# Optimization experiments

Measured on AMD Instinct MI355X. Metric: run time of the kernel, lower is better.

The kernel has to match this reference:

```python
import math
import jax, jax.numpy as jnp
from jax import lax


D_MODEL = 1024
BATCH = 8
SEQ = 2048
DEPTH = 1
DEC_BATCH = 16
DEC_SEQ = 64
PAST_LEN = 4096

PLE_DIM = 256
SB_WIDTH = D_MODEL // 2
SB_HEAD_DIM = 64
SB_HEADS = SB_WIDTH // SB_HEAD_DIM
SB_BLOCK = 128
SSM_WIDTH = D_MODEL // 2
SSM_GROUP = 16
SSM_GROUPS = SSM_WIDTH // SSM_GROUP
SSM_STATE = 64
D_FF = -(-8 * D_MODEL // (3 * 256)) * 256
IN_WIDTH = 3 * SB_WIDTH + SSM_WIDTH + 2 * D_MODEL
RMS_EPS = 1e-6


def _rmsnorm(x, gain):
    xf = x.astype(jnp.float32)
    y = xf * lax.rsqrt(jnp.mean(xf * xf, axis=-1, keepdims=True) + RMS_EPS)
    return (y * gain.astype(jnp.float32)).astype(x.dtype)


def _sb_block(qb, start, k, v, q_offset):
    z = jnp.einsum('bqhd,bkhd->bhqk', qb, k) * (SB_HEAD_DIM ** -0.5)
    t_pos = q_offset + start + jnp.arange(qb.shape[1])
    s_pos = jnp.arange(k.shape[1])
    visible = s_pos[None, :] < t_pos[:, None]
    log_keep = jnp.where(visible, jax.nn.log_sigmoid(-z), 0.0)
    after = lax.cumsum(log_keep, axis=3, reverse=True) - log_keep
    w = jnp.where(visible, jnp.exp(jax.nn.log_sigmoid(z) + after), 0.0)
    return jnp.einsum('bhqk,bkhd->bqhd', w, v)


def _stick_breaking(q, k, v, q_offset):
    bsz, lq = q.shape[0], q.shape[1]
    blk = min(SB_BLOCK, lq)
    nb = lq // blk
    qf = q.astype(jnp.float32).reshape(bsz, nb, blk, SB_HEADS, SB_HEAD_DIM)
    qf = jnp.moveaxis(qf, 1, 0)
    kf = k.astype(jnp.float32)
    vf = v.astype(jnp.float32)
    starts = jnp.arange(nb) * blk
    out = lax.map(lambda a: _sb_block(a[0], a[1], kf, vf, q_offset), (qf, starts))
    return jnp.moveaxis(out, 0, 1).reshape(bsz, lq, SB_HEADS, SB_HEAD_DIM)


def _s5(u, s_re0, s_im0, a_re, a_im, log_dt, b_re, b_im, c_re, c_im, d, w_glu):
    bsz, L, _ = u.shape
    uf = u.astype(jnp.float32).reshape(bsz, L, SSM_GROUPS, SSM_GROUP)
    a_re = a_re.astype(jnp.float32)
    a_im = a_im.astype(jnp.float32)
    dt = jnp.exp(log_dt.astype(jnp.float32))[:, None]
    mag = jnp.exp(a_re * dt)
    lb_re = mag * jnp.cos(a_im * dt)
    lb_im = mag * jnp.sin(a_im * dt)
    den = a_re * a_re + a_im * a_im
    nr, ni = lb_re - 1.0, lb_im
    f_re = (nr * a_re + ni * a_im) / den
    f_im = (ni * a_re - nr * a_im) / den
    b_re = b_re.astype(jnp.float32)
    b_im = b_im.astype(jnp.float32)
    bb_re = f_re[:, :, None] * b_re - f_im[:, :, None] * b_im
    bb_im = f_re[:, :, None] * b_im + f_im[:, :, None] * b_re
    bu_re = jnp.einsum('gpc,btgc->btgp', bb_re, uf)
    bu_im = jnp.einsum('gpc,btgc->btgp', bb_im, uf)
    s_re0 = s_re0.astype(jnp.float32)
    s_im0 = s_im0.astype(jnp.float32)
    bu_re = bu_re.at[:, 0].add(lb_re * s_re0 - lb_im * s_im0)
    bu_im = bu_im.at[:, 0].add(lb_re * s_im0 + lb_im * s_re0)
    ar = jnp.broadcast_to(lb_re, bu_re.shape)
    ai = jnp.broadcast_to(lb_im, bu_im.shape)

    def combine(e1, e2):
        ar1, ai1, br1, bi1 = e1
        ar2, ai2, br2, bi2 = e2
        return (ar2 * ar1 - ai2 * ai1,
                ar2 * ai1 + ai2 * ar1,
                ar2 * br1 - ai2 * bi1 + br2,
                ar2 * bi1 + ai2 * br1 + bi2)

    _, _, s_re, s_im = lax.associative_scan(combine, (ar, ai, bu_re, bu_im), axis=1)
    y = (jnp.einsum('gcp,btgp->btgc', c_re.astype(jnp.float32), s_re)
         - jnp.einsum('gcp,btgp->btgc', c_im.astype(jnp.float32), s_im)
         + d.astype(jnp.float32).reshape(SSM_GROUPS, SSM_GROUP) * uf)
    y = jax.nn.gelu(y.reshape(bsz, L, SSM_WIDTH))
    y = y * jax.nn.sigmoid(y @ w_glu.astype(jnp.float32))
    return y.astype(u.dtype), s_re[:, -1], s_im[:, -1]


def _layer(x, p, k_past, v_past, s_re0, s_im0, W):
    bsz, L, _ = x.shape
    h = _rmsnorm(x, W['norm_mix_pre'])
    proj = h @ W['w_in']
    q, k, v, u, g_attn, g_ssm = jnp.split(
        proj, [SB_WIDTH, 2 * SB_WIDTH, 3 * SB_WIDTH, 3 * SB_WIDTH + SSM_WIDTH,
               3 * SB_WIDTH + SSM_WIDTH + D_MODEL], axis=-1)
    q = q.reshape(bsz, L, SB_HEADS, SB_HEAD_DIM)
    k = k.reshape(bsz, L, SB_HEADS, SB_HEAD_DIM)
    v = v.reshape(bsz, L, SB_HEADS, SB_HEAD_DIM)
    if k_past is None:
        k_all, v_all, q_offset = k, v, 0
    else:
        k_all = jnp.concatenate([k_past, k.astype(k_past.dtype)], axis=1)
        v_all = jnp.concatenate([v_past, v.astype(v_past.dtype)], axis=1)
        q_offset = k_past.shape[1]
    o_attn = _stick_breaking(q, k_all, v_all, q_offset).reshape(bsz, L, SB_WIDTH).astype(x.dtype)
    o_ssm, s_re, s_im = _s5(u, s_re0, s_im0, W['ssm_a_re'], W['ssm_a_im'], W['ssm_log_dt'],
                            W['ssm_b_re'], W['ssm_b_im'], W['ssm_c_re'], W['ssm_c_im'],
                            W['ssm_d'], W['w_glu'])
    merged = (jax.nn.sigmoid(g_attn) * (o_attn @ W['w_branch_attn'])
              + jax.nn.sigmoid(g_ssm) * (o_ssm @ W['w_branch_ssm']))
    x = x + _rmsnorm(merged @ W['w_out'], W['norm_mix_post'])
    f = _rmsnorm(x, W['norm_ffn_pre'])
    f = (jax.nn.silu(f @ W['w_ffn_gate']) * (f @ W['w_ffn_up'])) @ W['w_ffn_down']
    x = x + _rmsnorm(f, W['norm_ffn_post'])
    gate = jax.nn.sigmoid(_rmsnorm(x, W['norm_ple_pre']) @ W['w_ple_gate'])
    pe = gate * (p @ W['w_ple_proj'])
    x = x + _rmsnorm(pe, W['norm_ple_post'])
    return x, k, v, s_re, s_im


def setup_inputs(seed: int = 0) -> dict:
    key = jax.random.key(seed)
    ks = iter(jax.random.split(key, 40))
    f32 = jnp.float32

    def nrm(shape, fan_in):
        return jax.random.normal(next(ks), shape, f32) * (fan_in ** -0.5)

    def gain(shape):
        return 1.0 + 0.05 * jax.random.normal(next(ks), shape, f32)

    a_im_base = math.pi * jnp.arange(SSM_STATE, dtype=f32)
    return {
        'x_prompt': jax.random.normal(next(ks), (BATCH, SEQ, D_MODEL), f32),
        'x_sample': jax.random.normal(next(ks), (DEC_BATCH, DEC_SEQ, D_MODEL), f32),
        'cache_k': jax.random.normal(next(ks), (DEPTH, DEC_BATCH, PAST_LEN, SB_HEADS, SB_HEAD_DIM), f32),
        'cache_v': jax.random.normal(next(ks), (DEPTH, DEC_BATCH, PAST_LEN, SB_HEADS, SB_HEAD_DIM), f32),
        'state_ssm_re': 0.3 * jax.random.normal(next(ks), (DEPTH, DEC_BATCH, SSM_GROUPS, SSM_STATE), f32),
        'state_ssm_im': 0.3 * jax.random.normal(next(ks), (DEPTH, DEC_BATCH, SSM_GROUPS, SSM_STATE), f32),
        'p_prompt': jax.random.normal(next(ks), (DEPTH, BATCH, SEQ, PLE_DIM), f32),
        'p_sample': jax.random.normal(next(ks), (DEPTH, DEC_BATCH, DEC_SEQ, PLE_DIM), f32),
        'norm_mix_pre': gain((DEPTH, D_MODEL)),
        'norm_mix_post': gain((DEPTH, D_MODEL)),
        'w_in': nrm((DEPTH, D_MODEL, IN_WIDTH), D_MODEL),
        'ssm_a_re': -0.5 + 0.01 * jax.random.normal(next(ks), (DEPTH, SSM_GROUPS, SSM_STATE), f32),
        'ssm_a_im': a_im_base + 0.01 * jax.random.normal(next(ks), (DEPTH, SSM_GROUPS, SSM_STATE), f32),
        'ssm_log_dt': jax.random.uniform(next(ks), (DEPTH, SSM_GROUPS), f32,
                                         minval=math.log(1e-3), maxval=math.log(1e-1)),
        'ssm_b_re': nrm((DEPTH, SSM_GROUPS, SSM_STATE, SSM_GROUP), SSM_GROUP),
        'ssm_b_im': nrm((DEPTH, SSM_GROUPS, SSM_STATE, SSM_GROUP), SSM_GROUP),
        'ssm_c_re': nrm((DEPTH, SSM_GROUPS, SSM_GROUP, SSM_STATE), SSM_STATE),
        'ssm_c_im': nrm((DEPTH, SSM_GROUPS, SSM_GROUP, SSM_STATE), SSM_STATE),
        'ssm_d': jax.random.normal(next(ks), (DEPTH, SSM_WIDTH), f32),
        'w_glu': nrm((DEPTH, SSM_WIDTH, SSM_WIDTH), SSM_WIDTH),
        'w_branch_attn': nrm((DEPTH, SB_WIDTH, D_MODEL), SB_WIDTH),
        'w_branch_ssm': nrm((DEPTH, SSM_WIDTH, D_MODEL), SSM_WIDTH),
        'w_out': nrm((DEPTH, D_MODEL, D_MODEL), D_MODEL),
        'norm_ffn_pre': gain((DEPTH, D_MODEL)),
        'norm_ffn_post': gain((DEPTH, D_MODEL)),
        'w_ffn_gate': nrm((DEPTH, D_MODEL, D_FF), D_MODEL),
        'w_ffn_up': nrm((DEPTH, D_MODEL, D_FF), D_MODEL),
        'w_ffn_down': nrm((DEPTH, D_FF, D_MODEL), D_FF),
        'norm_ple_pre': gain((DEPTH, D_MODEL)),
        'norm_ple_post': gain((DEPTH, D_MODEL)),
        'w_ple_gate': nrm((DEPTH, D_MODEL, D_MODEL), D_MODEL),
        'w_ple_proj': nrm((DEPTH, PLE_DIM, D_MODEL), PLE_DIM),
    }


def reference(x_prompt, x_sample, cache_k, cache_v, state_ssm_re, state_ssm_im, p_prompt, p_sample,
              norm_mix_pre, norm_mix_post, w_in, ssm_a_re, ssm_a_im, ssm_log_dt, ssm_b_re, ssm_b_im,
              ssm_c_re, ssm_c_im, ssm_d, w_glu, w_branch_attn, w_branch_ssm, w_out,
              norm_ffn_pre, norm_ffn_post, w_ffn_gate, w_ffn_up, w_ffn_down,
              norm_ple_pre, norm_ple_post, w_ple_gate, w_ple_proj):
    yp, ys = x_prompt, x_sample
    kp_l, vp_l, srp_l, sip_l = [], [], [], []
    ks_l, vs_l, srs_l, sis_l = [], [], [], []
    for i in range(DEPTH):
        W = dict(norm_mix_pre=norm_mix_pre[i], norm_mix_post=norm_mix_post[i], w_in=w_in[i],
                 ssm_a_re=ssm_a_re[i], ssm_a_im=ssm_a_im[i], ssm_log_dt=ssm_log_dt[i],
                 ssm_b_re=ssm_b_re[i], ssm_b_im=ssm_b_im[i], ssm_c_re=ssm_c_re[i], ssm_c_im=ssm_c_im[i],
                 ssm_d=ssm_d[i], w_glu=w_glu[i], w_branch_attn=w_branch_attn[i],
                 w_branch_ssm=w_branch_ssm[i], w_out=w_out[i],
                 norm_ffn_pre=norm_ffn_pre[i], norm_ffn_post=norm_ffn_post[i],
                 w_ffn_gate=w_ffn_gate[i], w_ffn_up=w_ffn_up[i], w_ffn_down=w_ffn_down[i],
                 norm_ple_pre=norm_ple_pre[i], norm_ple_post=norm_ple_post[i],
                 w_ple_gate=w_ple_gate[i], w_ple_proj=w_ple_proj[i])
        zero_state = jnp.zeros((x_prompt.shape[0], SSM_GROUPS, SSM_STATE), jnp.float32)
        yp, kp, vp, srp, sip = _layer(yp, p_prompt[i], None, None, zero_state, zero_state, W)
        ys, kn, vn, srs, sis = _layer(ys, p_sample[i], cache_k[i], cache_v[i],
                                      state_ssm_re[i], state_ssm_im[i], W)
        kp_l.append(kp); vp_l.append(vp); srp_l.append(srp); sip_l.append(sip)
        ks_l.append(kn); vs_l.append(vn); srs_l.append(srs); sis_l.append(sis)
    k_prompt = jnp.stack(kp_l)
    v_prompt = jnp.stack(vp_l)
    ssm_re_prompt = jnp.stack(srp_l)
    ssm_im_prompt = jnp.stack(sip_l)
    k_sample = jnp.stack(ks_l)
    v_sample = jnp.stack(vs_l)
    ssm_re_sample = jnp.stack(srs_l)
    ssm_im_sample = jnp.stack(sis_l)
    return (yp, ys, k_prompt, v_prompt, ssm_re_prompt, ssm_im_prompt,
            k_sample, v_sample, ssm_re_sample, ssm_im_sample)
```

## Files before the change

kernel.hip:

```cpp
#include <hip/hip_runtime.h>
#include <hip/hip_cooperative_groups.h>
#include <cstdio>
#include <cstdint>
namespace cg = cooperative_groups;

#define LAS __attribute__((address_space(3)))
typedef unsigned short bf16_t;
typedef short bf16x8 __attribute__((ext_vector_type(8)));
typedef float f32x4 __attribute__((ext_vector_type(4)));
typedef float f32x16 __attribute__((ext_vector_type(16)));
typedef unsigned u32x4 __attribute__((ext_vector_type(4)));
typedef unsigned u32x2 __attribute__((ext_vector_type(2)));

constexpr int MP = 16384, MS = 1024, M = MP + MS, NM = M / 256;
constexpr int D = 1024, DFF = 2816, SBW = 512, PLE = 256;
constexpr float EPS = 1e-6f;
constexpr size_t O_Y = 0, O_KP = 17825792, O_VP = 26214400, O_SRP = 34603008, O_SIP = 34619392, O_KS = 34635776, O_VS = 35160064, O_SRS = 35684352, O_SIS = 35717120;
constexpr size_t MiB = 1u << 20;
constexpr size_t WS_CTL = 0, CTL_BYTES = 1 * MiB;
constexpr size_t WS_SSQ1 = 64 * 1024, WS_SSQ2 = 192 * 1024, WS_SSQ3 = 320 * 1024;
constexpr size_t WS_WIN = 2 * MiB, WS_WGLU = 10 * MiB, WS_WBA = 11 * MiB, WS_WBS = 12 * MiB, WS_WOUT = 13 * MiB, WS_WGU = 15 * MiB, WS_WDN = 26 * MiB, WS_WPG = 32 * MiB, WS_WPP = 34 * MiB;
constexpr size_t WS_LB = 35 * MiB, WS_LB64 = WS_LB + 16 * 1024, WS_BB = WS_LB + 64 * 1024, WS_RS = WS_LB + 512 * 1024;
constexpr size_t WS_E = 36 * MiB;
constexpr size_t WS_XB = 40 * MiB, WS_Q = 74 * MiB, WS_U = 91 * MiB, WS_SGA = 125 * MiB, WS_SGS = 159 * MiB, WS_OA = 193 * MiB, WS_YS = 210 * MiB, WS_OS = 227 * MiB, WS_MG = 244 * MiB;
constexpr size_t WS_T = 278 * MiB, WS_PP = 346 * MiB, WS_PB = 380 * MiB, WS_END = 389 * MiB;
constexpr size_t WS_H = 74 * MiB;
static_assert(WS_H + (size_t)M * DFF * 2 <= WS_OA, "H overlay");
constexpr int LDS_BYTES = 147456;

struct Args { const float* in[32]; float* out; unsigned char* ws; };

__device__ __forceinline__ unsigned cvt_pk_bf16(float lo, float hi) { unsigned r; asm volatile("v_cvt_pk_bf16_f32 %0, %1, %2" : "=v"(r) : "v"(lo), "v"(hi)); return r; }
__device__ __forceinline__ unsigned f2bf(float f) { unsigned u = __builtin_bit_cast(unsigned, f); return (u + 0x7fffu + ((u >> 16) & 1u)) >> 16; }
__device__ __forceinline__ float bflo(unsigned w) { return __builtin_bit_cast(float, w << 16); }
__device__ __forceinline__ float bfhi(unsigned w) { return __builtin_bit_cast(float, w & 0xffff0000u); }
__device__ __forceinline__ u32x4 pack8(f32x4 a, f32x4 b) { u32x4 w; w.x = cvt_pk_bf16(a[0], a[1]); w.y = cvt_pk_bf16(a[2], a[3]); w.z = cvt_pk_bf16(b[0], b[1]); w.w = cvt_pk_bf16(b[2], b[3]); return w; }
__device__ __forceinline__ void unpack8(u32x4 w, f32x4& a, f32x4& b) { a = (f32x4){bflo(w.x), bfhi(w.x), bflo(w.y), bfhi(w.y)}; b = (f32x4){bflo(w.z), bfhi(w.z), bflo(w.w), bfhi(w.w)}; }
__device__ __forceinline__ float sigm(float x) { return __builtin_amdgcn_rcpf(1.0f + __expf(-x)); }
__device__ __forceinline__ f32x4 sigm4(f32x4 v) { return (f32x4){sigm(v[0]), sigm(v[1]), sigm(v[2]), sigm(v[3])}; }
__device__ __forceinline__ float wave_sum(float v) {
#pragma unroll
    for (int o = 1; o < 64; o <<= 1) v += __shfl_xor(v, o);
    return v;
}

namespace pg8 {
constexpr int BM = 256, BK = 64, HALF = 128, HTB = HALF * BK * 2, STAGE_BYTES = 8 * HTB, NXCD = 8, WGM = 8;
__device__ __forceinline__ int lds_byte(int r, int c) { const int st = (r >> 4) * 2 + (c >> 5), rr = r & 15, cc = c & 31, ob = rr * 64 + cc * 2; return st * 1024 + (ob ^ (((ob >> 9) & 1) << 5)); }
__device__ __forceinline__ void stage_rc(int b, int& R, int& C) { const int st = b / 1024, sb = b % 1024, swz = sb ^ (((sb >> 9) & 1) << 5); R = (st >> 1) * 16 + swz / 64; C = (st & 1) * 32 + (swz % 64) / 2; }
__device__ __forceinline__ int perm32(int rho) { const int n = rho >> 4, i = rho & 15; return 8 * (i >> 2) + 4 * n + (i & 3); }

enum { T_IN = 0, T_GLU, T_BA, T_PP, T_BS, T_OUT, T_GU, T_PG };
struct GUnit { const char* A; const char* Bt; int K, pm, pn, type; };
struct GDesc { const bf16_t* A; const bf16_t* Bt; int K, nN, type; };

__device__ __forceinline__ void map_unit(int L, const GDesc& d, GUnit& u) {
    const int nN = d.nN, nwg = NM * nN;
    int wgid = L; { const int q = nwg / NXCD, r = nwg % NXCD, xcd = wgid % NXCD, off = wgid / NXCD; wgid = (xcd < r ? xcd * (q + 1) : r * (q + 1) + (xcd - r) * q) + off; }
    const int nig = WGM * nN, gid = wgid / nig, fm = gid * WGM, gsz = (NM - fm) < WGM ? (NM - fm) : WGM;
    u.pm = fm + ((wgid % nig) % gsz); u.pn = (wgid % nig) / gsz; u.K = d.K; u.type = d.type;
    u.A = (const char*)d.A + (size_t)u.pm * 512 * d.K; u.Bt = (const char*)d.Bt + (size_t)u.pn * 512 * d.K;
}
struct Sched {
    GDesc d0, d1, d2; int nd, G, c;
    __device__ __forceinline__ bool next(int i, GUnit& u) const {
        long L = (long)i * G + c;
        const int n0 = NM * d0.nN; if (L < n0) { map_unit((int)L, d0, u); return true; } L -= n0;
        if (nd < 2) return false;
        const int n1 = NM * d1.nN; if (L < n1) { map_unit((int)L, d1, u); return true; } L -= n1;
        if (nd < 3) return false;
        const int n2 = NM * d2.nN; if (L < n2) { map_unit((int)L, d2, u); return true; }
        return false;
    }
};

template <int TMASK> struct Epi {
    float* out; unsigned char* ws; float* ssq;
    __device__ __forceinline__ void operator()(const f32x4 (&acc)[2][2][4][2], const GUnit& u, int wr, int wc, int fr, int fq) const {
        const int rowb = u.pm * 256 + wr * 64 + fr, colb = u.pn * 256 + wc * 32 + 8 * fq;
        const float* RS = (const float*)(ws + WS_RS);
        const int type = u.type, pn = u.pn;
#define HAS(t) (((TMASK >> (t)) & 1) && (TMASK == (1 << (t)) || type == (t)))
        if (HAS(T_IN)) {
            bf16_t* Qb = (bf16_t*)(ws + WS_Q); float* Ub = (float*)(ws + WS_U); bf16_t* SGA = (bf16_t*)(ws + WS_SGA); bf16_t* SGS = (bf16_t*)(ws + WS_SGS);
            const bool pr = u.pm < 64;
#pragma unroll
            for (int ai = 0; ai < 2; ++ai)
#pragma unroll
                for (int m = 0; m < 4; ++m) {
                    const int row = rowb + ai * 128 + m * 16; const float rs = RS[row];
                    float* kd = pr ? out + O_KP + (size_t)row * 512 : out + O_KS + (size_t)(row - MP) * 512;
                    float* vd = pr ? out + O_VP + (size_t)row * 512 : out + O_VS + (size_t)(row - MP) * 512;
#pragma unroll
                    for (int bj = 0; bj < 2; ++bj) {
                        const int col = colb + bj * 128; const f32x4 v0 = acc[ai][bj][m][0] * rs, v1 = acc[ai][bj][m][1] * rs;
                        if (pn < 2) *(u32x4*)(Qb + (size_t)row * 512 + col) = pack8(v0, v1);
                        else if (pn < 4) { float* p = kd + (col - 512); *(f32x4*)p = v0; *(f32x4*)(p + 4) = v1; }
                        else if (pn < 6) { float* p = vd + (col - 1024); *(f32x4*)p = v0; *(f32x4*)(p + 4) = v1; }
                        else if (pn < 8) { float* p = Ub + (size_t)row * 512 + (col - 1536); *(f32x4*)p = v0; *(f32x4*)(p + 4) = v1; }
                        else if (pn < 12) *(u32x4*)(SGA + (size_t)row * 1024 + (col - 2048)) = pack8(sigm4(v0), sigm4(v1));
                        else *(u32x4*)(SGS + (size_t)row * 1024 + (col - 3072)) = pack8(sigm4(v0), sigm4(v1));
                    }
                }
        } else if (HAS(T_GLU)) {
            const bf16_t* YS = (const bf16_t*)(ws + WS_YS); bf16_t* OS = (bf16_t*)(ws + WS_OS);
#pragma unroll
            for (int ai = 0; ai < 2; ++ai)
#pragma unroll
                for (int m = 0; m < 4; ++m) {
                    const int row = rowb + ai * 128 + m * 16;
#pragma unroll
                    for (int bj = 0; bj < 2; ++bj) {
                        const size_t o = (size_t)row * 512 + colb + bj * 128; f32x4 y0, y1; unpack8(*(const u32x4*)(YS + o), y0, y1);
                        *(u32x4*)(OS + o) = pack8(y0 * sigm4(acc[ai][bj][m][0]), y1 * sigm4(acc[ai][bj][m][1]));
                    }
                }
        } else if (HAS(T_BA)) {
            const bf16_t* SGA = (const bf16_t*)(ws + WS_SGA); bf16_t* MG = (bf16_t*)(ws + WS_MG);
#pragma unroll
            for (int ai = 0; ai < 2; ++ai)
#pragma unroll
                for (int m = 0; m < 4; ++m) {
                    const int row = rowb + ai * 128 + m * 16;
#pragma unroll
                    for (int bj = 0; bj < 2; ++bj) {
                        const size_t o = (size_t)row * 1024 + colb + bj * 128; f32x4 g0, g1; unpack8(*(const u32x4*)(SGA + o), g0, g1);
                        *(u32x4*)(MG + o) = pack8(g0 * acc[ai][bj][m][0], g1 * acc[ai][bj][m][1]);
                    }
                }
        } else if (HAS(T_BS)) {
            const bf16_t* SGS = (const bf16_t*)(ws + WS_SGS); bf16_t* MG = (bf16_t*)(ws + WS_MG);
#pragma unroll
            for (int ai = 0; ai < 2; ++ai)
#pragma unroll
                for (int m = 0; m < 4; ++m) {
                    const int row = rowb + ai * 128 + m * 16;
#pragma unroll
                    for (int bj = 0; bj < 2; ++bj) {
                        const size_t o = (size_t)row * 1024 + colb + bj * 128; f32x4 g0, g1, a0, a1; unpack8(*(const u32x4*)(SGS + o), g0, g1); unpack8(*(const u32x4*)(MG + o), a0, a1);
                        *(u32x4*)(MG + o) = pack8(a0 + g0 * acc[ai][bj][m][0], a1 + g1 * acc[ai][bj][m][1]);
                    }
                }
        } else if (HAS(T_PP)) {
            bf16_t* PP = (bf16_t*)(ws + WS_PP);
#pragma unroll
            for (int ai = 0; ai < 2; ++ai)
#pragma unroll
                for (int m = 0; m < 4; ++m) {
                    const int row = rowb + ai * 128 + m * 16;
#pragma unroll
                    for (int bj = 0; bj < 2; ++bj) *(u32x4*)(PP + (size_t)row * 1024 + colb + bj * 128) = pack8(acc[ai][bj][m][0], acc[ai][bj][m][1]);
                }
        } else if (HAS(T_OUT)) {
            float* T = (float*)(ws + WS_T);
#pragma unroll
            for (int ai = 0; ai < 2; ++ai)
#pragma unroll
                for (int m = 0; m < 4; ++m) {
                    const int row = rowb + ai * 128 + m * 16; float s = 0.f;
#pragma unroll
                    for (int bj = 0; bj < 2; ++bj) {
                        const f32x4 v0 = acc[ai][bj][m][0], v1 = acc[ai][bj][m][1]; float* p = T + (size_t)row * 1024 + colb + bj * 128; *(f32x4*)p = v0; *(f32x4*)(p + 4) = v1;
                        s += (v0[0] * v0[0] + v0[1] * v0[1]) + (v0[2] * v0[2] + v0[3] * v0[3]) + (v1[0] * v1[0] + v1[1] * v1[1]) + (v1[2] * v1[2] + v1[3] * v1[3]);
                    }
                    s += __shfl_xor(s, 16); s += __shfl_xor(s, 32);
                    if (fq == 0) atomicAdd(ssq + row, s);
                }
        } else if (HAS(T_GU)) {
            bf16_t* H = (bf16_t*)(ws + WS_H);
#pragma unroll
            for (int ai = 0; ai < 2; ++ai)
#pragma unroll
// ... 234 lines not shown
        float vx[2][2][8];
#pragma unroll
        for (int dh = 0; dh < 2; ++dh)
#pragma unroll
            for (int s = 0; s < 2; ++s)
#pragma unroll
                for (int kk = 0; kk < 8; ++kk) vx[dh][s][kk] = vp[(size_t)(16 * hi + 8 * s + kk) * 512 + 32 * dh + q];
        f32x16 st;
#pragma unroll
        for (int r = 0; r < 16; ++r) st[r] = 0.f;
#pragma unroll
        for (int ds = 0; ds < 4; ++ds) { const bf16x8 kf = __builtin_bit_cast(bf16x8, pack8(kx[2 * ds], kx[2 * ds + 1])); st = __builtin_amdgcn_mfma_f32_32x32x16_bf16(kf, qf[ds], st, 0, 0, 0); }
        float lk[16], zz[16]; float run = 0.f;
        const int s0 = 32 * kt + 16 * hi;
#pragma unroll
        for (int r = 15; r >= 0; --r) {
            const float z = st[r] * 0.125f; const bool vis = (s0 + r) < Pq;
            const float sp = fmaxf(z, 0.f) + __logf(1.0f + __expf(-fabsf(z)));
            const float l = vis ? -sp : 0.f;
            zz[r] = vis ? (z + l + run) : -1e30f;
            lk[r] = l; run += l;
        }
        const float oth = __shfl_xor(run, 32);
        const float add = carry + (hi == 0 ? oth : 0.f);
        float w[16];
#pragma unroll
        for (int r = 0; r < 16; ++r) w[r] = __expf(zz[r] + add);
        carry += run + oth;
        u32x4 wb0, wb1;
        wb0.x = cvt_pk_bf16(w[0], w[1]); wb0.y = cvt_pk_bf16(w[2], w[3]); wb0.z = cvt_pk_bf16(w[4], w[5]); wb0.w = cvt_pk_bf16(w[6], w[7]);
        wb1.x = cvt_pk_bf16(w[8], w[9]); wb1.y = cvt_pk_bf16(w[10], w[11]); wb1.z = cvt_pk_bf16(w[12], w[13]); wb1.w = cvt_pk_bf16(w[14], w[15]);
        const bf16x8 wf0 = __builtin_bit_cast(bf16x8, wb0), wf1 = __builtin_bit_cast(bf16x8, wb1);
#pragma unroll
        for (int dh = 0; dh < 2; ++dh) {
            u32x4 v0, v1;
            v0.x = cvt_pk_bf16(vx[dh][0][0], vx[dh][0][1]); v0.y = cvt_pk_bf16(vx[dh][0][2], vx[dh][0][3]); v0.z = cvt_pk_bf16(vx[dh][0][4], vx[dh][0][5]); v0.w = cvt_pk_bf16(vx[dh][0][6], vx[dh][0][7]);
            v1.x = cvt_pk_bf16(vx[dh][1][0], vx[dh][1][1]); v1.y = cvt_pk_bf16(vx[dh][1][2], vx[dh][1][3]); v1.z = cvt_pk_bf16(vx[dh][1][4], vx[dh][1][5]); v1.w = cvt_pk_bf16(vx[dh][1][6], vx[dh][1][7]);
            if (dh == 0) { o0 = __builtin_amdgcn_mfma_f32_32x32x16_bf16(__builtin_bit_cast(bf16x8, v0), wf0, o0, 0, 0, 0); o0 = __builtin_amdgcn_mfma_f32_32x32x16_bf16(__builtin_bit_cast(bf16x8, v1), wf1, o0, 0, 0, 0); }
            else { o1 = __builtin_amdgcn_mfma_f32_32x32x16_bf16(__builtin_bit_cast(bf16x8, v0), wf0, o1, 0, 0, 0); o1 = __builtin_amdgcn_mfma_f32_32x32x16_bf16(__builtin_bit_cast(bf16x8, v1), wf1, o1, 0, 0, 0); }
        }
        if (__all(carry < -104.0f)) break;
    }
    bf16_t* Op = (bf16_t*)(ws + WS_OA) + (size_t)(m0 + q) * 512 + h * 64;
#pragma unroll
    for (int j = 0; j < 4; ++j) {
        u32x2 w0, w1; w0.x = cvt_pk_bf16(o0[4 * j], o0[4 * j + 1]); w0.y = cvt_pk_bf16(o0[4 * j + 2], o0[4 * j + 3]); w1.x = cvt_pk_bf16(o1[4 * j], o1[4 * j + 1]); w1.y = cvt_pk_bf16(o1[4 * j + 2], o1[4 * j + 3]);
        *(u32x2*)(Op + 8 * j + 4 * hi) = w0; *(u32x2*)(Op + 32 + 8 * j + 4 * hi) = w1;
    }
}

template <bool PASS2>
__device__ __forceinline__ void ssm_item(int item, const Args& a, LAS unsigned char* wl, int lane) {
    asm volatile("" : "+v"(lane));
    unsigned char* ws = a.ws; float* out = a.out;
    int b, chunk, g, row0; bool samp = false;
    if (!PASS2) { b = item / 992; const int rem = item - b * 992; chunk = rem >> 5; g = rem & 31; row0 = b * 2048 + chunk * 64; }
    else if (item < 8192) { b = item >> 10; chunk = (item >> 5) & 31; g = item & 31; row0 = b * 2048 + chunk * 64; }
    else { const int it = item - 8192; b = it >> 5; g = it & 31; chunk = 0; row0 = MP + b * 64; samp = true; }
    const int p = lane, gp = g * 64 + p;
    const float* LB = (const float*)(ws + WS_LB); const float* BB = (const float*)(ws + WS_BB);
    const float lre = LB[gp], lim = LB[2048 + gp];
    float bbr[16], bbi[16];
#pragma unroll
    for (int c4 = 0; c4 < 4; ++c4) { const f32x4 x = *(const f32x4*)(BB + (size_t)gp * 16 + 4 * c4), y = *(const f32x4*)(BB + 32768 + (size_t)gp * 16 + 4 * c4);
#pragma unroll
        for (int e = 0; e < 4; ++e) { bbr[4 * c4 + e] = x[e]; bbi[4 * c4 + e] = y[e]; } }
    LAS float* ubuf = (LAS float*)wl;
    LAS bf16_t* sbuf = (LAS bf16_t*)(wl + 4096);
    const float* U = (const float*)(ws + WS_U);
#pragma unroll
    for (int i = 0; i < 4; ++i) { const int t = (lane >> 2) + 16 * i; *(LAS f32x4*)(ubuf + t * 16 + (lane & 3) * 4) = *(const f32x4*)(U + (size_t)(row0 + t) * 512 + g * 16 + (lane & 3) * 4); }
    float sre = 0.f, sim = 0.f;
    bf16x8 cf[4]; float dv = 0.f;
    if (PASS2) {
        if (samp) { sre = a.in[4][(size_t)(b * 32 + g) * 64 + p]; sim = a.in[5][(size_t)(b * 32 + g) * 64 + p]; }
        else {
            const float* LB64 = (const float*)(ws + WS_LB64); const float l6r = LB64[gp], l6i = LB64[2048 + gp];
            const float* E = (const float*)(ws + WS_E) + (size_t)b * 32 * 4096 + gp;
            for (int j = 0; j < chunk; ++j) { const float er = E[(size_t)j * 4096], ei = E[(size_t)j * 4096 + 2048]; const float nr = l6r * sre - l6i * sim + er, ni = l6r * sim + l6i * sre + ei; sre = nr; sim = ni; }
        }
        const int n = lane & 15, kg = lane >> 4;
#pragma unroll
        for (int ks = 0; ks < 4; ++ks) {
            const float* src = (ks < 2 ? a.in[16] : a.in[17]) + (size_t)(g * 16 + n) * 64 + (32 * (ks & 1) + 8 * kg);
            f32x4 x0 = *(const f32x4*)src, x1 = *(const f32x4*)(src + 4); if (ks >= 2) { x0 = -x0; x1 = -x1; }
            cf[ks] = __builtin_bit_cast(bf16x8, pack8(x0, x1));
        }
        dv = a.in[18][g * 16 + n];
    }
    asm volatile("s_waitcnt lgkmcnt(0)" ::: "memory");
    for (int tb = 0; tb < 4; ++tb) {
#pragma unroll
        for (int tt = 0; tt < 16; ++tt) {
            const LAS f32x4* up = (const LAS f32x4*)(ubuf + (tb * 16 + tt) * 16);
            const f32x4 u0 = up[0], u1 = up[1], u2 = up[2], u3 = up[3];
            float br = 0.f, bi = 0.f;
#pragma unroll
            for (int e = 0; e < 4; ++e) { br += bbr[e] * u0[e]; bi += bbi[e] * u0[e]; }
#pragma unroll
            for (int e = 0; e < 4; ++e) { br += bbr[4 + e] * u1[e]; bi += bbi[4 + e] * u1[e]; }
#pragma unroll
            for (int e = 0; e < 4; ++e) { br += bbr[8 + e] * u2[e]; bi += bbi[8 + e] * u2[e]; }
#pragma unroll
            for (int e = 0; e < 4; ++e) { br += bbr[12 + e] * u3[e]; bi += bbi[12 + e] * u3[e]; }
            const float nr = lre * sre - lim * sim + br, ni = lre * sim + lim * sre + bi; sre = nr; sim = ni;
            if (PASS2) { sbuf[tt * 136 + p] = (bf16_t)f2bf(sre); sbuf[tt * 136 + 64 + p] = (bf16_t)f2bf(sim); }
        }
        if (PASS2) {
            f32x4 y = (f32x4){0.f, 0.f, 0.f, 0.f};
            const int n = lane & 15, kg = lane >> 4;
#pragma unroll
            for (int ks = 0; ks < 4; ++ks) { const bf16x8 af = *(const LAS bf16x8*)(sbuf + n * 136 + 32 * ks + 8 * kg); y = __builtin_amdgcn_mfma_f32_16x16x32_bf16(af, cf[ks], y, 0, 0, 0); }
            bf16_t* YS = (bf16_t*)(ws + WS_YS);
#pragma unroll
            for (int r = 0; r < 4; ++r) {
                const int t = tb * 16 + 4 * kg + r; const float yv = y[r] + dv * ubuf[t * 16 + n];
                const float ge = yv * sigm(1.5957691216057308f * (yv + 0.044715f * yv * yv * yv));
                YS[(size_t)(row0 + t) * 512 + g * 16 + n] = (bf16_t)f2bf(ge);
            }
        }
    }
    if (!PASS2) { float* E = (float*)(ws + WS_E) + ((size_t)b * 32 + chunk) * 4096 + gp; E[0] = sre; E[2048] = sim; }
    else if (samp) { out[O_SRS + (size_t)(b * 32 + g) * 64 + p] = sre; out[O_SIS + (size_t)(b * 32 + g) * 64 + p] = sim; }
    else if (chunk == 31) { out[O_SRP + (size_t)(b * 32 + g) * 64 + p] = sre; out[O_SIP + (size_t)(b * 32 + g) * 64 + p] = sim; }
    asm volatile("s_waitcnt lgkmcnt(0)" ::: "memory");
}

__device__ __forceinline__ void row_pass(int mode, const Args& a, int gw, int NGW, int lane) {
    asm volatile("" : "+v"(lane));
    unsigned char* ws = a.ws; float* Y = a.out + O_Y;
    const float* T = (const float*)(ws + WS_T);
    const float* ssq = (const float*)(ws + (mode == 0 ? WS_SSQ1 : mode == 1 ? WS_SSQ2 : WS_SSQ3));
    const float* gain = a.in[mode == 0 ? 9 : mode == 1 ? 24 : 29];
    bf16_t* XB = (bf16_t*)(ws + WS_XB); float* RS = (float*)(ws + WS_RS);
    f32x4 gv[4];
#pragma unroll
    for (int j = 0; j < 4; ++j) gv[j] = *(const f32x4*)(gain + 4 * (lane + 64 * j));
    for (int row = gw; row < M; row += NGW) {
        const float* xr = (mode == 0) ? (row < MP ? a.in[0] + (size_t)row * D : a.in[1] + (size_t)(row - MP) * D) : Y + (size_t)row * D;
        const float rs = 1.0f / sqrtf(ssq[row] * (1.0f / D) + EPS);
        float ss = 0.f;
#pragma unroll
        for (int j = 0; j < 4; ++j) {
            const int c = 4 * (lane + 64 * j);
            const f32x4 x = *(const f32x4*)(xr + c), t = *(const f32x4*)(T + (size_t)row * D + c);
            const f32x4 v = x + t * gv[j] * rs;
            *(f32x4*)(Y + (size_t)row * D + c) = v;
            if (mode < 2) { ss += (v[0] * v[0] + v[1] * v[1]) + (v[2] * v[2] + v[3] * v[3]); u32x2 w; w.x = cvt_pk_bf16(v[0], v[1]); w.y = cvt_pk_bf16(v[2], v[3]); *(u32x2*)(XB + (size_t)row * D + c) = w; }
        }
        if (mode < 2) { ss = wave_sum(ss); if (lane == 0) RS[row] = 1.0f / sqrtf(ss * (1.0f / D) + EPS); }
    }
}

__global__ void __launch_bounds__(512, 2) fwd_kernel(Args a) {
    extern __shared__ __attribute__((aligned(16))) unsigned char lds_raw[];
    LAS unsigned char* lds = (LAS unsigned char*)lds_raw;
    cg::grid_group grid = cg::this_grid();
    const int tid = threadIdx.x, lane = tid & 63, wave = __builtin_amdgcn_readfirstlane(tid >> 6);
    const int G = gridDim.x, gw = blockIdx.x * 8 + wave, NGW = G * 8;
    unsigned char* ws = a.ws;
#define GEMM1(Ap, Bp, Kv, nNv, Tv, SSQ) do { pg8::Sched S; S.nd = 1; S.G = G; S.c = blockIdx.x; S.d0 = pg8::GDesc{(const bf16_t*)(ws + (Ap)), (const bf16_t*)(ws + (Bp)), (Kv), (nNv), (Tv)}; S.d1 = S.d0; S.d2 = S.d0; \
        pg8::Epi<(1 << (Tv))> E; E.out = a.out; E.ws = ws; E.ssq = (float*)(ws + (SSQ)); pg8::gemm_phase(lds, S, E); } while (0)
    phase_prep(a, lds, gw, NGW, wave, lane);
    grid.sync();
    GEMM1(WS_XB, WS_WIN, 1024, 16, pg8::T_IN, WS_SSQ1);
    grid.sync();
    for (int it = gw; it < 4352 + 7936; it += NGW) { if (it < 4352) attn_item(it, a, lane); else ssm_item<false>(it - 4352, a, lds + wave * 16384, lane); }
    grid.sync();
    for (int it = gw; it < 8704; it += NGW) ssm_item<true>(it, a, lds + wave * 16384, lane);
    grid.sync();
    { pg8::Sched S; S.nd = 3; S.G = G; S.c = blockIdx.x;
      S.d0 = pg8::GDesc{(const bf16_t*)(ws + WS_OA), (const bf16_t*)(ws + WS_WBA), 512, 4, pg8::T_BA};
      S.d1 = pg8::GDesc{(const bf16_t*)(ws + WS_YS), (const bf16_t*)(ws + WS_WGLU), 512, 2, pg8::T_GLU};
      S.d2 = pg8::GDesc{(const bf16_t*)(ws + WS_PB), (const bf16_t*)(ws + WS_WPP), 256, 4, pg8::T_PP};
      pg8::Epi<(1 << pg8::T_BA) | (1 << pg8::T_GLU) | (1 << pg8::T_PP)> E; E.out = a.out; E.ws = ws; E.ssq = nullptr; pg8::gemm_phase(lds, S, E); }
    grid.sync();
    GEMM1(WS_OS, WS_WBS, 512, 4, pg8::T_BS, WS_SSQ1);
    grid.sync();
    GEMM1(WS_MG, WS_WOUT, 1024, 4, pg8::T_OUT, WS_SSQ1);
    grid.sync();
    row_pass(0, a, gw, NGW, lane);
    grid.sync();
    GEMM1(WS_XB, WS_WGU, 1024, 22, pg8::T_GU, WS_SSQ1);
    grid.sync();
    GEMM1(WS_H, WS_WDN, 2816, 4, pg8::T_OUT, WS_SSQ2);
    grid.sync();
    row_pass(1, a, gw, NGW, lane);
    grid.sync();
    GEMM1(WS_XB, WS_WPG, 1024, 4, pg8::T_PG, WS_SSQ3);
    grid.sync();
    row_pass(2, a, gw, NGW, lane);
#undef GEMM1
}

extern "C" void kernel_launch(void* const* d_in, const int* in_sizes, int n_in, void* d_out, int out_size, void* d_ws, size_t ws_size, hipStream_t stream) {
    static int grid = 0;
    if (grid == 0) {
        if (n_in != 32 || ws_size < WS_END) { fprintf(stderr, "kernel_launch: unexpected n_in %d / ws_size %zu\n", n_in, ws_size); grid = -1; return; }
        int dev = 0, cus = 0, per_cu = 0;
        hipGetDevice(&dev); hipDeviceGetAttribute(&cus, hipDeviceAttributeMultiprocessorCount, dev);
        hipFuncSetAttribute((const void*)fwd_kernel, hipFuncAttributeMaxDynamicSharedMemorySize, LDS_BYTES);
        hipOccupancyMaxActiveBlocksPerMultiprocessor(&per_cu, (const void*)fwd_kernel, 512, LDS_BYTES);
        if (per_cu < 1) per_cu = 1;
        grid = cus * per_cu;
        (void)hipGetLastError();
    }
    if (grid < 0) return;
    hipMemsetAsync((char*)d_ws + WS_CTL, 0, CTL_BYTES, stream);
    Args a{};
    for (int i = 0; i < 32; ++i) a.in[i] = (const float*)d_in[i];
    a.out = (float*)d_out; a.ws = (unsigned char*)d_ws;
    void* args[] = {&a};
    hipError_t e = hipLaunchCooperativeKernel((const void*)fwd_kernel, dim3(grid), dim3(512), args, LDS_BYTES, stream);
    if (e != hipSuccess) fprintf(stderr, "cooperative launch failed: %s (grid %d)\n", hipGetErrorString(e), grid);
}
```

Before: 1.441 ms.

## Replace cooperative grid syncs with hierarchical per-XCD atomic barrier

Adds a two-level barrier: blocks first arrive on a per-XCD counter, then one representative per XCD arrives on a global top counter, with generation counters for release. It replaces all but the first cooperative grid.sync calls, aiming to cut the cross-die atomic traffic and latency of the flat grid barrier. Each block registers its XCC id once at startup, and the first barrier use counts how many blocks sit on each XCD. The spin loops include a timeout escape, which could quietly break synchronisation if it fires, and memory visibility now relies on hand-placed fences.

```diff
diff --git a/kernel.hip b/kernel.hip
--- a/kernel.hip
+++ b/kernel.hip
@@ -18,6 +18,7 @@
 constexpr size_t O_Y = 0, O_KP = 17825792, O_VP = 26214400, O_SRP = 34603008, O_SIP = 34619392, O_KS = 34635776, O_VS = 35160064, O_SRS = 35684352, O_SIS = 35717120;
 constexpr size_t MiB = 1u << 20;
 constexpr size_t WS_CTL = 0, CTL_BYTES = 1 * MiB;
+constexpr size_t WS_BAR = 16 * 1024;
 constexpr size_t WS_SSQ1 = 64 * 1024, WS_SSQ2 = 192 * 1024, WS_SSQ3 = 320 * 1024;
 constexpr size_t WS_WIN = 2 * MiB, WS_WGLU = 10 * MiB, WS_WBA = 11 * MiB, WS_WBS = 12 * MiB, WS_WOUT = 13 * MiB, WS_WGU = 15 * MiB, WS_WDN = 26 * MiB, WS_WPG = 32 * MiB, WS_WPP = 34 * MiB;
 constexpr size_t WS_LB = 35 * MiB, WS_LB64 = WS_LB + 16 * 1024, WS_BB = WS_LB + 64 * 1024, WS_RS = WS_LB + 512 * 1024;
@@ -558,6 +559,67 @@
     }
 }
 
+#define XB_TMO      128
+#define XB_XCNT(j)  (256  + 64 * (j))
+#define XB_XSUB(j)  (1280 + 64 * (j))
+#define XB_XGEN(j)  (2304 + 64 * (j))
+#define XB_TOP      3328
+#define XB_TOPGEN   3392
+#define XCD_BAR_WORDS 3456
+#define XB_SPIN_CAP (1u << 18)
+__device__ __forceinline__ unsigned xb_ld(unsigned* p)              { return __hip_atomic_load(p, __ATOMIC_RELAXED, __HIP_MEMORY_SCOPE_AGENT); }
+__device__ __forceinline__ unsigned xb_add(unsigned* p, unsigned v) { return __hip_atomic_fetch_add(p, v, __ATOMIC_RELAXED, __HIP_MEMORY_SCOPE_AGENT); }
+__device__ __forceinline__ unsigned xb_xcc_id() { return (unsigned)__builtin_amdgcn_s_getreg((3 << 11) | 20) & 0xFu; }
+#define XB_SPIN(cond, bar) do { unsigned _sp = 0; while (cond) { __builtin_amdgcn_s_sleep(1); \
+    if ((++_sp & 255u) == 0u) { if (xb_ld(&(bar)[XB_TMO])) break; if (_sp > XB_SPIN_CAP) { atomicAdd(&(bar)[XB_TMO], 1u); break; } } } } while (0)
+struct XcdBarrier { unsigned* bar; unsigned x; volatile LAS unsigned* st; };
+__device__ __forceinline__ XcdBarrier xcd_barrier_post(unsigned* bar, volatile LAS unsigned* st) {
+    XcdBarrier b; b.bar = bar; b.x = xb_xcc_id(); b.st = st;
+    if (threadIdx.x == 0) (void)xb_add(&bar[XB_XCNT(b.x)], 1u);
+    return b;
+}
+__device__ __forceinline__ void xcd_barrier_complete(unsigned* bar, unsigned x, unsigned& nloc, unsigned& nx) {
+    const unsigned G = gridDim.x * gridDim.y * gridDim.z;
+    unsigned sum, cnt, mine, sp = 0u;
+    for (;;) {
+        sum = 0u; cnt = 0u; mine = 0u;
+#pragma unroll
+        for (unsigned j = 0; j < 16; ++j) { const unsigned c = xb_ld(&bar[XB_XCNT(j)]); sum += c; cnt += (c > 0u) ? 1u : 0u; mine = (j == x) ? c : mine; }
+        if (sum == G) break;
+        __builtin_amdgcn_s_sleep(1);
+        if ((++sp & 255u) == 0u) { if (xb_ld(&bar[XB_TMO])) break; if (sp > XB_SPIN_CAP) { atomicAdd(&bar[XB_TMO], 1u); break; } }
+    }
+    nloc = mine > 0u ? mine : 1u; nx = cnt > 0u ? cnt : 1u;
+}
+__device__ __forceinline__ void xcd_barrier(const XcdBarrier& b) {
+    asm volatile("s_waitcnt vmcnt(0)" ::: "memory");
+    __syncthreads();
+    if (threadIdx.x == 0) {
+        unsigned* bar = b.bar;
+        __builtin_amdgcn_s_waitcnt(0);
+        unsigned nloc = b.st[0], nx = b.st[1];
+        if (nloc == 0u) { xcd_barrier_complete(bar, b.x, nloc, nx); b.st[0] = nloc; b.st[1] = nx; }
+        const unsigned old = xb_add(&bar[XB_XSUB(b.x)], 1u);
+        const unsigned gen = old / nloc;
+        if (old + 1u == (gen + 1u) * nloc) {
+            __builtin_amdgcn_fence(__ATOMIC_RELEASE, "agent");
+            asm volatile("s_waitcnt vmcnt(0)" ::: "memory");
+            const unsigned og = xb_add(&bar[XB_TOP], 1u);
+            const unsigned tg = og / nx;
+            if (og + 1u == (tg + 1u) * nx) xb_add(&bar[XB_TOPGEN], 1u);
+            else XB_SPIN(xb_ld(&bar[XB_TOPGEN]) == tg, bar);
+            __builtin_amdgcn_fence(__ATOMIC_ACQUIRE, "agent");
+            xb_add(&bar[XB_XGEN(b.x)], 1u);
+            asm volatile("s_waitcnt vmcnt(0)" ::: "memory");
+        } else {
+            XB_SPIN(xb_ld(&bar[XB_XGEN(b.x)]) == gen, bar);
+            __builtin_amdgcn_fence(__ATOMIC_ACQUIRE, "agent");
+            asm volatile("s_waitcnt vmcnt(0)" ::: "memory");
+        }
+    }
+    __syncthreads();
+}
+
 __global__ void __launch_bounds__(512, 2) fwd_kernel(Args a) {
     extern __shared__ __attribute__((aligned(16))) unsigned char lds_raw[];
     LAS unsigned char* lds = (LAS unsigned char*)lds_raw;
@@ -565,36 +627,39 @@
     const int tid = threadIdx.x, lane = tid & 63, wave = __builtin_amdgcn_readfirstlane(tid >> 6);
     const int G = gridDim.x, gw = blockIdx.x * 8 + wave, NGW = G * 8;
     unsigned char* ws = a.ws;
+    if (tid < 4) ((LAS unsigned*)(lds + 131072))[tid] = 0u;
+    __syncthreads();
+    const XcdBarrier xbar = xcd_barrier_post((unsigned*)(ws + WS_BAR), (volatile LAS unsigned*)(lds + 131072));
 #define GEMM1(Ap, Bp, Kv, nNv, Tv, SSQ) do { pg8::Sched S; S.nd = 1; S.G = G; S.c = blockIdx.x; S.d0 = pg8::GDesc{(const bf16_t*)(ws + (Ap)), (const bf16_t*)(ws + (Bp)), (Kv), (nNv), (Tv)}; S.d1 = S.d0; S.d2 = S.d0; \
         pg8::Epi<(1 << (Tv))> E; E.out = a.out; E.ws = ws; E.ssq = (float*)(ws + (SSQ)); pg8::gemm_phase(lds, S, E); } while (0)
     phase_prep(a, lds, gw, NGW, wave, lane);
     grid.sync();
     GEMM1(WS_XB, WS_WIN, 1024, 16, pg8::T_IN, WS_SSQ1);
-    grid.sync();
+    xcd_barrier(xbar);
     for (int it = gw; it < 4352 + 7936; it += NGW) { if (it < 4352) attn_item(it, a, lane); else ssm_item<false>(it - 4352, a, lds + wave * 16384, lane); }
-    grid.sync();
+    xcd_barrier(xbar);
     for (int it = gw; it < 8704; it += NGW) ssm_item<true>(it, a, lds + wave * 16384, lane);
-    grid.sync();
+    xcd_barrier(xbar);
     { pg8::Sched S; S.nd = 3; S.G = G; S.c = blockIdx.x;
       S.d0 = pg8::GDesc{(const bf16_t*)(ws + WS_OA), (const bf16_t*)(ws + WS_WBA), 512, 4, pg8::T_BA};
       S.d1 = pg8::GDesc{(const bf16_t*)(ws + WS_YS), (const bf16_t*)(ws + WS_WGLU), 512, 2, pg8::T_GLU};
       S.d2 = pg8::GDesc{(const bf16_t*)(ws + WS_PB), (const bf16_t*)(ws + WS_WPP), 256, 4, pg8::T_PP};
       pg8::Epi<(1 << pg8::T_BA) | (1 << pg8::T_GLU) | (1 << pg8::T_PP)> E; E.out = a.out; E.ws = ws; E.ssq = nullptr; pg8::gemm_phase(lds, S, E); }
-    grid.sync();
+    xcd_barrier(xbar);
     GEMM1(WS_OS, WS_WBS, 512, 4, pg8::T_BS, WS_SSQ1);
-    grid.sync();
+    xcd_barrier(xbar);
     GEMM1(WS_MG, WS_WOUT, 1024, 4, pg8::T_OUT, WS_SSQ1);
-    grid.sync();
+    xcd_barrier(xbar);
     row_pass(0, a, gw, NGW, lane);
-    grid.sync();
+    xcd_barrier(xbar);
     GEMM1(WS_XB, WS_WGU, 1024, 22, pg8::T_GU, WS_SSQ1);
-    grid.sync();
+    xcd_barrier(xbar);
     GEMM1(WS_H, WS_WDN, 2816, 4, pg8::T_OUT, WS_SSQ2);
-    grid.sync();
+    xcd_barrier(xbar);
     row_pass(1, a, gw, NGW, lane);
-    grid.sync();
+    xcd_barrier(xbar);
     GEMM1(WS_XB, WS_WPG, 1024, 4, pg8::T_PG, WS_SSQ3);
-    grid.sync();
+    xcd_barrier(xbar);
     row_pass(2, a, gw, NGW, lane);
 #undef GEMM1
 }
```

Measured after the change: 1.153 ms. -20.0%, faster.
